# Kernel tuning notes

Measured on AMD Instinct MI355X. Metric: run time of the kernel, lower is better.

The kernel has to match this reference:

```python
"""Hybrid decoder block (Griffin-style parallel gated merge of two token mixers).

Per layer:
  h = RMSNorm(x)
  one combined projection h @ w_in -> columns for: DSA attention q/k/v, DSA indexer q/k/weights,
      differential-attention q/k/v, and the two per-branch sigmoid gates
  branch A: DSA sparse attention (indexer I[t,s] = sum_h w[t,h] relu(q_idx[t,h].k_idx[s]),
      causal top-k with k = min(256, L/4), attention over the gathered selected keys)
  branch B: differential attention (softmax(q1 k1) - lambda softmax(q2 k2)) v, headwise RMSNorm
  each branch projected to D_MODEL, merged with per-channel sigmoid gates, one output projection
  x = x + mix ; x = x + SwiGLU(RMSNorm(x)) ; final RMSNorm
Inputs: x (BATCH, SEQ, D_MODEL) float32; positions (BATCH, SEQ) int32; weights stacked on a leading DEPTH axis.
Output: (BATCH, SEQ, D_MODEL).
"""
import math
import jax, jax.numpy as jnp
from jax import lax


D_MODEL = 1024
BATCH = 2
SEQ = 8192
DEPTH = 1

HEAD_DIM = 64
DSA_HEADS = 8
DSA_WIDTH = DSA_HEADS * HEAD_DIM
IDX_HEADS = 8
IDX_DIM = 32
TOPK_MAX = 256
DIFF_HEADS = 4
DIFF_DIM = 64
DIFF_VDIM = 2 * DIFF_DIM
DIFF_QK_WIDTH = DIFF_HEADS * 2 * DIFF_DIM
DIFF_WIDTH = DIFF_HEADS * DIFF_VDIM
DIFF_SUBLN_EPS = 1e-5
N_BRANCH = 2
ROPE_THETA = 500000.0
ROT_FRACTION = 4
ROT_DIM_HEAD = HEAD_DIM // ROT_FRACTION
ROT_DIM_IDX = IDX_DIM // ROT_FRACTION
Q_BLOCK = 128
FFN_MULT = 256
D_FF = -(-8 * D_MODEL // (3 * FFN_MULT)) * FFN_MULT
NORM_EPS = 1e-6

IN_SPLITS = (
    DSA_WIDTH,
    DSA_WIDTH,
    DSA_WIDTH,
    IDX_HEADS * IDX_DIM,
    IDX_DIM,
    IDX_HEADS,
    DIFF_QK_WIDTH,
    DIFF_QK_WIDTH,
    DIFF_WIDTH,
    N_BRANCH * D_MODEL,
)
D_IN = sum(IN_SPLITS)


def rmsnorm(x, g, eps=NORM_EPS):
    xf = x.astype(jnp.float32)
    y = xf * lax.rsqrt(jnp.mean(xf * xf, axis=-1, keepdims=True) + eps)
    return (y * g.astype(jnp.float32)).astype(x.dtype)


def layernorm(x, g, b, eps=NORM_EPS):
    xf = x.astype(jnp.float32)
    mu = jnp.mean(xf, axis=-1, keepdims=True)
    xc = xf - mu
    y = xc * lax.rsqrt(jnp.mean(xc * xc, axis=-1, keepdims=True) + eps)
    return (y * g.astype(jnp.float32) + b.astype(jnp.float32)).astype(x.dtype)


def rope_tables(positions, rot_dim):
    inv_freq = jnp.power(jnp.float32(ROPE_THETA), -jnp.arange(0, rot_dim, 2, dtype=jnp.float32) / rot_dim)
    ang = positions.astype(jnp.float32)[..., None] * inv_freq
    return jnp.cos(ang), jnp.sin(ang)


def apply_partial_rope(x, cos, sin):
    half = cos.shape[-1]
    x1 = x[..., :half]
    x2 = x[..., half:2 * half]
    xp = x[..., 2 * half:]
    c = cos[:, :, None, :].astype(x.dtype)
    s = sin[:, :, None, :].astype(x.dtype)
    return jnp.concatenate([x1 * c - x2 * s, x2 * c + x1 * s, xp], axis=-1)


def split_columns(proj):
    outs = []
    start = 0
    for size in IN_SPLITS:
        outs.append(proj[..., start:start + size])
        start += size
    return outs


def dsa_sparse_attention(q, k, v, q_idx, k_idx, w_idx, n_top):
    B, S = q.shape[0], q.shape[1]
    att_scale = HEAD_DIM ** -0.5
    w_idx = w_idx * (IDX_HEADS ** -0.5 * IDX_DIM ** -0.5)
    s_pos = jnp.arange(S)

    def block(i):
        q0 = i * Q_BLOCK
        qb = lax.dynamic_slice_in_dim(q, q0, Q_BLOCK, axis=1)
        qib = lax.dynamic_slice_in_dim(q_idx, q0, Q_BLOCK, axis=1)
        wib = lax.dynamic_slice_in_dim(w_idx, q0, Q_BLOCK, axis=1)
        t_pos = q0 + jnp.arange(Q_BLOCK)
        causal = s_pos[None, :] <= t_pos[:, None]
        logits = jnp.einsum('bqhd,bsd->bqhs', qib, k_idx)
        score = jnp.einsum('bqhs,bqh->bqs', jax.nn.relu(logits), wib).astype(jnp.float32)
        score = jnp.where(causal[None], score, -jnp.inf)
        _, sel = lax.top_k(score, n_top)
        valid = sel <= t_pos[None, :, None]
        kg = jax.vmap(lambda kb, ib: kb[ib])(k, sel)
        vg = jax.vmap(lambda vb, ib: vb[ib])(v, sel)
        sc = jnp.einsum('bqhd,bqkhd->bhqk', qb, kg).astype(jnp.float32) * att_scale
        sc = jnp.where(valid[:, None], sc, -jnp.inf)
        p = jax.nn.softmax(sc, axis=-1).astype(v.dtype)
        return jnp.einsum('bhqk,bqkhd->bqhd', p, vg)

    out = lax.map(block, jnp.arange(S // Q_BLOCK))
    return jnp.moveaxis(out, 0, 1).reshape(B, S, DSA_WIDTH)


def differential_attention(q, k, v, lam):
    B, S = q.shape[0], q.shape[1]
    scale = DIFF_DIM ** -0.5
    s_pos = jnp.arange(S)

    def block(i):
        q0 = i * Q_BLOCK
        qb = lax.dynamic_slice_in_dim(q, q0, Q_BLOCK, axis=1)
        t_pos = q0 + jnp.arange(Q_BLOCK)
        causal = s_pos[None, :] <= t_pos[:, None]
        sc = jnp.einsum('bqhmd,bshmd->bhmqs', qb, k).astype(jnp.float32) * scale
        sc = jnp.where(causal, sc, -jnp.inf)
        a = jax.nn.softmax(sc, axis=-1)
        a = a[:, :, 0] - lam * a[:, :, 1]
        return jnp.einsum('bhqs,bshe->bqhe', a.astype(v.dtype), v)

    out = lax.map(block, jnp.arange(S // Q_BLOCK))
    return jnp.moveaxis(out, 0, 1).reshape(B, S, DIFF_HEADS, DIFF_VDIM)


def setup_inputs(seed: int = 0) -> dict:
    key = jax.random.key(seed)
    ks = jax.random.split(key, 20)
    f32 = jnp.float32

    def normal(k, shape, std):
        return jax.random.normal(k, shape, dtype=f32) * std

    def gain(k, shape):
        return 1.0 + normal(k, shape, 0.02)

    return {
        'x': normal(ks[0], (BATCH, SEQ, D_MODEL), 1.0),
        'positions': jnp.broadcast_to(jnp.arange(SEQ, dtype=jnp.int32), (BATCH, SEQ)),
        'norm_mix_g': gain(ks[1], (DEPTH, D_MODEL)),
        'w_in': normal(ks[2], (DEPTH, D_MODEL, D_IN), D_MODEL ** -0.5),
        'idx_k_norm_g': gain(ks[3], (DEPTH, IDX_DIM)),
        'idx_k_norm_b': normal(ks[4], (DEPTH, IDX_DIM), 0.02),
        'diff_lambda_q1': normal(ks[5], (DEPTH, DIFF_DIM), 0.1),
        'diff_lambda_k1': normal(ks[6], (DEPTH, DIFF_DIM), 0.1),
        'diff_lambda_q2': normal(ks[7], (DEPTH, DIFF_DIM), 0.1),
        'diff_lambda_k2': normal(ks[8], (DEPTH, DIFF_DIM), 0.1),
        'diff_subln_g': gain(ks[9], (DEPTH, DIFF_VDIM)),
        'gate_b': normal(ks[10], (DEPTH, N_BRANCH * D_MODEL), 0.02),
        'w_branch_dsa': normal(ks[11], (DEPTH, DSA_WIDTH, D_MODEL), DSA_WIDTH ** -0.5),
        'w_branch_diff': normal(ks[12], (DEPTH, DIFF_WIDTH, D_MODEL), DIFF_WIDTH ** -0.5),
        'w_out': normal(ks[13], (DEPTH, D_MODEL, D_MODEL), D_MODEL ** -0.5),
        'norm_ffn_g': gain(ks[14], (DEPTH, D_MODEL)),
        'w_ffn_in': normal(ks[15], (DEPTH, D_MODEL, 2 * D_FF), D_MODEL ** -0.5),
        'w_ffn_out': normal(ks[16], (DEPTH, D_FF, D_MODEL), D_FF ** -0.5),
        'norm_final_g': gain(ks[17], (D_MODEL,)),
    }


def reference(x, positions, norm_mix_g, w_in, idx_k_norm_g, idx_k_norm_b,
              diff_lambda_q1, diff_lambda_k1, diff_lambda_q2, diff_lambda_k2,
              diff_subln_g, gate_b, w_branch_dsa, w_branch_diff, w_out,
              norm_ffn_g, w_ffn_in, w_ffn_out, norm_final_g):
    B, S = x.shape[0], x.shape[1]
    n_top = min(TOPK_MAX, S // 4)
    cos_h, sin_h = rope_tables(positions, ROT_DIM_HEAD)
    cos_i, sin_i = rope_tables(positions, ROT_DIM_IDX)

    for l in range(DEPTH):
        lam_init = 0.8 - 0.6 * math.exp(-0.3 * l)

        h = rmsnorm(x, norm_mix_g[l])
        proj = h @ w_in[l]
        (q_a, k_a, v_a, q_i, k_i, w_i, q_b, k_b, v_b, g) = split_columns(proj)

        q_a = apply_partial_rope(q_a.reshape(B, S, DSA_HEADS, HEAD_DIM), cos_h, sin_h)
        k_a = apply_partial_rope(k_a.reshape(B, S, DSA_HEADS, HEAD_DIM), cos_h, sin_h)
        v_a = v_a.reshape(B, S, DSA_HEADS, HEAD_DIM)
        q_i = apply_partial_rope(q_i.reshape(B, S, IDX_HEADS, IDX_DIM), cos_i, sin_i)
        k_i = layernorm(k_i, idx_k_norm_g[l], idx_k_norm_b[l])
        k_i = apply_partial_rope(k_i[:, :, None, :], cos_i, sin_i)[:, :, 0, :]
        o_a = dsa_sparse_attention(q_a, k_a, v_a, q_i, k_i, w_i, n_top)

        q_b = apply_partial_rope(q_b.reshape(B, S, 2 * DIFF_HEADS, DIFF_DIM), cos_h, sin_h)
        k_b = apply_partial_rope(k_b.reshape(B, S, 2 * DIFF_HEADS, DIFF_DIM), cos_h, sin_h)
        q_b = q_b.reshape(B, S, DIFF_HEADS, 2, DIFF_DIM)
        k_b = k_b.reshape(B, S, DIFF_HEADS, 2, DIFF_DIM)
        v_b = v_b.reshape(B, S, DIFF_HEADS, DIFF_VDIM)
        lam = (jnp.exp(jnp.sum(diff_lambda_q1[l] * diff_lambda_k1[l]).astype(jnp.float32))
               - jnp.exp(jnp.sum(diff_lambda_q2[l] * diff_lambda_k2[l]).astype(jnp.float32))
               + lam_init)
        o_b = differential_attention(q_b, k_b, v_b, lam)
        o_b = rmsnorm(o_b, diff_subln_g[l], eps=DIFF_SUBLN_EPS) * (1.0 - lam_init)
        o_b = o_b.reshape(B, S, DIFF_WIDTH)

        gates = jax.nn.sigmoid(g + gate_b[l]).reshape(B, S, N_BRANCH, D_MODEL)
        merged = (gates[:, :, 0] * (o_a @ w_branch_dsa[l])
                  + gates[:, :, 1] * (o_b @ w_branch_diff[l]))
        x = x + merged @ w_out[l]

        h = rmsnorm(x, norm_ffn_g[l])
        gu = h @ w_ffn_in[l]
        x = x + (jax.nn.silu(gu[..., :D_FF]) * gu[..., D_FF:]) @ w_ffn_out[l]

    return rmsnorm(x, norm_final_g)
```

## Files before the change

kernel.hip:

```cpp
#include <hip/hip_runtime.h>
#include <hip/hip_cooperative_groups.h>
#include <cstdint>
#include <cstdio>

#define DI __device__ __forceinline__
typedef unsigned short bf16_t;
typedef short bf16x8 __attribute__((ext_vector_type(8)));
typedef float f32x16 __attribute__((ext_vector_type(16)));
typedef float f32x4 __attribute__((ext_vector_type(4)));
typedef unsigned u32x4 __attribute__((ext_vector_type(4)));
typedef unsigned long long u64;

constexpr int NB = 2, S = 8192, D = 1024, M = NB * S;
constexpr int NPROJ = 5632, DFF = 2816, NFF1 = 5632;
constexpr float C2 = 0.125f * 1.4426950408889634f;
constexpr float ROPE_THETA = 500000.0f;

constexpr size_t MiB = 1u << 20;
constexpr size_t WS_CTL = 0;
constexpr size_t WS_WT_IN = 1 * MiB, WS_WT_FF1 = 12 * MiB, WS_WT_FF2 = 23 * MiB, WS_WT_OUT = 29 * MiB, WS_WT_DSA = 31 * MiB, WS_WT_DIFF = 32 * MiB;
constexpr size_t WS_ROPE_H = 33 * MiB, WS_ROPE_I = 34 * MiB, WS_ROWSS1 = 34 * MiB + 512 * 1024;
constexpr size_t WS_XN = 36 * MiB, WS_MASK = 36 * MiB, WS_T = 36 * MiB;
constexpr size_t WS_QA = 68 * MiB, WS_KA = 84 * MiB, WS_VA = 100 * MiB, WS_QB = 116 * MiB, WS_KB = 132 * MiB, WS_VB = 148 * MiB;
constexpr size_t WS_QI = 164 * MiB, WS_KI = 172 * MiB, WS_WI = 173 * MiB;
constexpr size_t WS_G = 174 * MiB, WS_ROWSS2 = 238 * MiB;
constexpr size_t WS_MERGED = 84 * MiB, WS_X1B = 116 * MiB, WS_HF = 148 * MiB;
constexpr size_t WS_END = 256 * MiB;
constexpr size_t DO_OB1 = 0, DO_OBN = 32 * MiB;

DI int lane_id_asm() { int l; asm volatile("v_mbcnt_lo_u32_b32 %0, -1, 0\n\tv_mbcnt_hi_u32_b32 %0, -1, %0" : "=v"(l)); return l; }
DI float bf2f(bf16_t v) { return __uint_as_float((unsigned)v << 16); }
DI bf16_t f2bf(float f) { unsigned u = __float_as_uint(f); return (bf16_t)((u + 0x7fffu + ((u >> 16) & 1u)) >> 16); }
DI unsigned pk2(float lo, float hi) { return (unsigned)f2bf(lo) | ((unsigned)f2bf(hi) << 16); }
DI int crow(int r, int hi) { return (r & 3) + 8 * (r >> 2) + 4 * hi; }
DI float wave_sum(float v) {
#pragma unroll
    for (int o = 1; o < 64; o <<= 1) v += __shfl_xor(v, o);
    return v;
}
DI float wave_max(float v) {
#pragma unroll
    for (int o = 1; o < 64; o <<= 1) v = fmaxf(v, __shfl_xor(v, o));
    return v;
// ... 761 lines not shown
    #pragma unroll
    for(int i=0;i<4;++i){const int row=i*8+(lane>>3),ch=lane&7; const u32x4 v=*(const u32x4*)(stg+row*64+ch*8); ATTN_STORE16(Ow+(long)row*OP+ch*8,v);} }
  asm volatile("s_waitcnt lgkmcnt(0)\n\ts_barrier":::"memory");
  #undef DMA_K
  #undef DMA_V
  #undef CMASK
  #undef START
  #undef RESC
  #undef ROT
}
constexpr int ATTN_LDS_BYTES=LDS_BYTES;
#undef SBAR
#undef WAIT_BAR
}
constexpr int IX_SLOT = 8288;
constexpr int IX_HIST_OFF = 4 * IX_SLOT * 4;
constexpr int IX_CL_OFF = IX_HIST_OFF + 8 * 512 * 4;
constexpr int IX_LDS = IX_CL_OFF + 8 * 64 * 8;
DI int ix_bin(float x, float lo, float scale) { const int b = (int)((x - lo) * scale); return b > 511 ? 511 : b; }

DI void index_phase(unsigned char* ws, char* ldsc, int G, int bx, const int wid_s) {
    const int lane = lane_id_asm(), wid = wid_s, r32 = lane & 31, hi = lane >> 5;
    float* sc = (float*)ldsc;
    unsigned* hist = (unsigned*)(ldsc + IX_HIST_OFF) + wid * 512;
    uint2* clist = (uint2*)(ldsc + IX_CL_OFF) + wid * 64;
    const bf16_t* QI = (const bf16_t*)(ws + WS_QI); const bf16_t* KI = (const bf16_t*)(ws + WS_KI); const float* WI = (const float*)(ws + WS_WI);
    u64* MASK = (u64*)(ws + WS_MASK);
    for (int item = bx; item < 2048; item += G) {
        const int b = item >> 10, j = item & 1023, gA = 2047 - j, gB = j, rowbase = b * S;
        const int nA = 4 * gA + 4, nB = 4 * gB + 4, offB = (nA + 63) & ~63;
        {
            bf16x8 qa0, qa1, qb0, qb1; float wa[16], wb[16];
            { const int row = r32 & 3, head = r32 >> 2;
              const bf16_t* pa = QI + (size_t)(rowbase + 4 * gA + row) * 256 + head * 32 + 8 * hi; qa0 = *(const bf16x8*)pa; qa1 = *(const bf16x8*)(pa + 16);
              const bf16_t* pb = QI + (size_t)(rowbase + 4 * gB + row) * 256 + head * 32 + 8 * hi; qb0 = *(const bf16x8*)pb; qb1 = *(const bf16x8*)(pb + 16); }
#pragma unroll
            for (int jj = 0; jj < 4; ++jj)
#pragma unroll
                for (int row = 0; row < 4; ++row) {
                    wa[4 * jj + row] = WI[(size_t)(rowbase + 4 * gA + row) * 8 + 2 * jj + hi];
                    wb[4 * jj + row] = WI[(size_t)(rowbase + 4 * gB + row) * 8 + 2 * jj + hi];
                }
            const int ntAr = (nA + 31) >> 5, ntB = (nB + 31) >> 5;
            const f32x16 zero = {};
            for (int k = wid; k < ntAr; k += 8) {
                const bf16_t* kp = KI + (size_t)(rowbase + 32 * k + r32) * 32 + 8 * hi;
                const bf16x8 k0 = *(const bf16x8*)kp, k1 = *(const bf16x8*)(kp + 16);
                const int key = 32 * k + r32;
                {
                    f32x16 acc = MFMA32(qa0, k0, zero); acc = MFMA32(qa1, k1, acc);
                    float s[4];
#pragma unroll
                    for (int row = 0; row < 4; ++row) {
                        float t = wa[row] * fmaxf(acc[row], 0.f);
                        t += wa[4 + row] * fmaxf(acc[4 + row], 0.f); t += wa[8 + row] * fmaxf(acc[8 + row], 0.f); t += wa[12 + row] * fmaxf(acc[12 + row], 0.f);
                        s[row] = (t + __shfl_xor(t, 32)) + 0.0f;
                    }
                    sc[(2 * hi) * IX_SLOT + key] = hi ? s[2] : s[0]; sc[(2 * hi + 1) * IX_SLOT + key] = hi ? s[3] : s[1];
                }
                if (k < ntB) {
                    f32x16 acc = MFMA32(qb0, k0, zero); acc = MFMA32(qb1, k1, acc);
                    float s[4];
#pragma unroll
                    for (int row = 0; row < 4; ++row) {
                        float t = wb[row] * fmaxf(acc[row], 0.f);
                        t += wb[4 + row] * fmaxf(acc[4 + row], 0.f); t += wb[8 + row] * fmaxf(acc[8 + row], 0.f); t += wb[12 + row] * fmaxf(acc[12 + row], 0.f);
                        s[row] = (t + __shfl_xor(t, 32)) + 0.0f;
                    }
                    sc[(2 * hi) * IX_SLOT + offB + key] = hi ? s[2] : s[0]; sc[(2 * hi + 1) * IX_SLOT + offB + key] = hi ? s[3] : s[1];
                }
            }
        }
        __syncthreads();
        {
            const int slot = wid & 3, isB = wid >> 2, t = 4 * (isB ? gB : gA) + slot, n = t + 1;
            const float* base = sc + slot * IX_SLOT + (isB ? offB : 0);
            const size_t R = (size_t)rowbase + t;
            const int nw_all = 4 * (t >> 8) + 4;
            unsigned T = 0u; int kstar = 0;
            if (n > 256) {
                float lo = INFINITY, hv = -INFINITY;
                for (int i = lane * 4; i < n; i += 256) {
                    const f32x4 v = *(const f32x4*)(base + i);
#pragma unroll
                    for (int e = 0; e < 4; ++e) if (i + e < n) { lo = fminf(lo, v[e]); hv = fmaxf(hv, v[e]); }
                }
#pragma unroll
                for (int o = 1; o < 64; o <<= 1) { lo = fminf(lo, __shfl_xor(lo, o)); hv = fmaxf(hv, __shfl_xor(hv, o)); }
                const float scale = (hv > lo) ? 512.0f / (hv - lo) : 0.f;
                *(u32x4*)(hist + 8 * lane) = (u32x4){0u, 0u, 0u, 0u}; *(u32x4*)(hist + 8 * lane + 4) = (u32x4){0u, 0u, 0u, 0u};
                __builtin_amdgcn_fence(__ATOMIC_RELEASE, "workgroup");
                for (int i = lane; i < n; i += 64) __hip_atomic_fetch_add(&hist[ix_bin(base[i], lo, scale)], 1u, __ATOMIC_RELAXED, __HIP_MEMORY_SCOPE_WORKGROUP);
                __builtin_amdgcn_fence(__ATOMIC_ACQ_REL, "workgroup");
                const u32x4 h0 = *(const u32x4*)(hist + 8 * lane), h1 = *(const u32x4*)(hist + 8 * lane + 4);
                const unsigned hc[8] = {h0.x, h0.y, h0.z, h0.w, h1.x, h1.y, h1.z, h1.w};
                unsigned Ssum = (h0.x + h0.y) + (h0.z + h0.w) + (h1.x + h1.y) + (h1.z + h1.w);
#pragma unroll
                for (int o = 1; o < 64; o <<= 1) { const unsigned v = __shfl_down(Ssum, o); if (lane + o < 64) Ssum += v; }
                const u64 balS = __ballot(Ssum >= 256u);
                const int Ls = 63 - __clzll((long long)balS);
                const unsigned Snext = __shfl_down(Ssum, 1);
                unsigned cum = (lane < 63) ? Snext : 0u; int bsel = 0; unsigned abv = 0u; bool found = false;
#pragma unroll
                for (int e = 7; e >= 0; --e) { if (!found) { if (cum + hc[e] >= 256u) { bsel = 8 * lane + e; abv = cum; found = true; } else cum += hc[e]; } }
                const int bstar = __shfl(bsel, Ls); const int need = 256 - (int)__shfl(abv, Ls);
                int m = 0;
                for (int c0 = 0; c0 < n; c0 += 64) {
                    const int i = c0 + lane; const bool valid = i < n; const float x = valid ? base[i] : 0.f;
                    const bool cand = valid && ix_bin(x, lo, scale) == bstar;
                    const u64 bal = __ballot(cand);
                    if (cand) { const int pos = m + __popcll(bal & ((1ull << lane) - 1ull)); if (pos < 64) clist[pos] = make_uint2(fkey(x), (unsigned)i); }
                    m += __popcll(bal);
                }
                __builtin_amdgcn_fence(__ATOMIC_ACQ_REL, "workgroup");
                if (m <= 64) {
                    unsigned mu = 0u, mk = 0u; if (lane < m) { const uint2 e = clist[lane]; mu = e.x; mk = e.y; }
                    int rank = 0;
                    for (int jx = 0; jx < m; ++jx) { const unsigned uj = __shfl(mu, jx), kj = __shfl(mk, jx); rank += ((uj > mu) || (uj == mu && kj < mk)) ? 1 : 0; }
                    const u64 balr = __ballot(lane < m && rank == need - 1);
                    const int src = __ffsll((long long)balr) - 1;
                    T = __shfl(mu, src); kstar = (int)__shfl(mk, src);
                } else {
                    unsigned Tb = 0u;
                    for (int bit = 31; bit >= 0; --bit) {
                        const unsigned cd = Tb | (1u << bit); unsigned c = 0u;
                        for (int i = lane; i < n; i += 64) c += (fkey(base[i]) >= cd) ? 1u : 0u;
                        if (wave_sum_u(c) >= 256u) Tb = cd;
                    }
                    unsigned cg = 0u; for (int i = lane; i < n; i += 64) cg += (fkey(base[i]) > Tb) ? 1u : 0u;
                    const unsigned nd = 256u - wave_sum_u(cg);
                    int lk = 0, hk = n - 1;
                    while (lk < hk) { const int mid = (lk + hk) >> 1; unsigned c = 0u; for (int i = lane; i <= mid; i += 64) c += (fkey(base[i]) == Tb) ? 1u : 0u; if (wave_sum_u(c) >= nd) hk = mid; else lk = mid + 1; }
                    T = Tb; kstar = lk;
                }
            }
            u64 myw = 0ull;
            for (int c = 0; c < nw_all; ++c) {
                const int i = 64 * c + lane; const bool valid = i < n; const unsigned u = valid ? fkey(base[i]) : 0u;
                const bool sel = valid && (u > T || (u == T && i <= kstar));
                const u64 bal = __ballot(sel);
                if ((c & 63) == lane) myw = bal;
                if ((c & 63) == 63 || c == nw_all - 1) { const int w = (c & ~63) + lane; if (w <= c) MASK[R * 128 + w] = myw; }
            }
        }
        __syncthreads();
    }
}
#define XB_TMO      128
#define XB_XCNT(j)  (256  + 64 * (j))
#define XB_XSUB(j)  (1280 + 64 * (j))
#define XB_XGEN(j)  (2304 + 64 * (j))
#define XB_TOP      3328
#define XB_TOPGEN   3392
#define XCD_BAR_WORDS 3456
#define XB_SPIN_CAP (1u << 18)
#define LAS __attribute__((address_space(3)))

// ... 238 lines not shown
                const float rs = 1.0f / sqrtf(((s4[0] + s4[1]) + (s4[2] + s4[3])) * (1.0f / 1024.0f) + 1e-6f);
                f32x4 h0, h1;
#pragma unroll
                for (int i = 0; i < 4; ++i) {
                    const float g0 = acc[ai][0][m][0][i] * rs, g1 = acc[ai][0][m][1][i] * rs;
                    h0[i] = g0 * sigmoidf_(g0) * (acc[ai][1][m][0][i] * rs); h1[i] = g1 * sigmoidf_(g1) * (acc[ai][1][m][1][i] * rs);
                }
                *(u32x4*)(HF + (size_t)row * DFF) = pack8(h0, h1);
            }
    }
};

namespace cg = cooperative_groups;
constexpr int MK_THREADS = 512, MK_LDS = 159744, MK_MISC_OFF = MK_LDS - 64;
static_assert(IX_LDS <= MK_MISC_OFF && XCD_BAR_WORDS * 4 <= 16384 && attn_body::ATTN_LDS_BYTES <= MK_LDS && pg8::STAGE_BYTES <= MK_LDS, "LDS map");
struct MArgs { const float* in[19]; float* out; unsigned char* ws; int ph_lo, ph_hi; };
enum { PH_PRO = 0, PH_INPROJ = 1, PH_IXDIFF = 2, PH_DSACMB = 3, PH_BRANCH = 4, PH_OUT = 5, PH_FF1 = 6, PH_FF2 = 7, PH_FINAL = 8, PH_END = 9 };

DI void prologue_phase(const MArgs& a, char* ldsc, int vcu, int G, const int wid_s) {
    const int lane = lane_id_asm(), wid = wid_s;
    float* scr = (float*)ldsc + wid * (64 * 33);
    const int gw = vcu * 8 + wid, NGW = G * 8;
    unsigned char* ws = a.ws;
    for (int it = gw; it < IT_ALL; it += NGW) {
        int r = it;
        if (r < IT_IN) { transpose_item<1>(a.in[3], 1024, 5416, a.in[2], (bf16_t*)(ws + WS_WT_IN), r, 176, scr, lane); continue; } r -= IT_IN;
        if (r < IT_FF1) { transpose_item<2>(a.in[16], 1024, 5632, a.in[15], (bf16_t*)(ws + WS_WT_FF1), r, 176, scr, lane); continue; } r -= IT_FF1;
        if (r < IT_FF2) { transpose_item<0>(a.in[17], 2816, 1024, nullptr, (bf16_t*)(ws + WS_WT_FF2), r, 32, scr, lane); continue; } r -= IT_FF2;
        if (r < IT_OUT) { transpose_item<0>(a.in[14], 1024, 1024, nullptr, (bf16_t*)(ws + WS_WT_OUT), r, 32, scr, lane); continue; } r -= IT_OUT;
        if (r < IT_DSA) { transpose_item<0>(a.in[12], 512, 1024, nullptr, (bf16_t*)(ws + WS_WT_DSA), r, 32, scr, lane); continue; } r -= IT_DSA;
        transpose_item<0>(a.in[13], 512, 1024, nullptr, (bf16_t*)(ws + WS_WT_DIFF), r, 32, scr, lane);
// ... 31 lines not shown
            const unsigned aw = *(const unsigned*)(OB1 + (size_t)m * 1024 + (2 * h) * 128 + 2 * lane);
            const unsigned cw = *(const unsigned*)(OB1 + (size_t)m * 1024 + (2 * h + 1) * 128 + 2 * lane);
            const float v0 = __uint_as_float(aw << 16) - lam * __uint_as_float(cw << 16), v1 = __uint_as_float(aw & 0xffff0000u) - lam * __uint_as_float(cw & 0xffff0000u);
            const float ss = wave_sum(v0 * v0 + v1 * v1);
            const float rs = 0.8f / sqrtf(ss * (1.f / 128.f) + 1e-5f);
            *(unsigned*)(OBN + (size_t)m * 512 + h * 128 + 2 * lane) = cvtpk(v0 * rs * g0, v1 * rs * g1);
        }
    }
}
DI void final_phase(const MArgs& a, int vcu, int G, const int wid_s) {
    const int lane = lane_id_asm(), gw = vcu * 8 + wid_s, NGW = G * 8;
    const float* RS = (const float*)(a.ws + WS_ROWSS2); const f32x4* gv = (const f32x4*)a.in[18] + lane;
    for (int m = gw; m < M; m += NGW) {
        const f32x4* rp = (const f32x4*)(RS + (size_t)m * 16); const f32x4 s4 = (rp[0] + rp[1]) + (rp[2] + rp[3]);
        const float rs = 1.0f / sqrtf(((s4[0] + s4[1]) + (s4[2] + s4[3])) * (1.0f / 1024.0f) + 1e-6f);
        f32x4* o = (f32x4*)(a.out + (size_t)m * D) + lane;
#pragma unroll
        for (int j = 0; j < 4; ++j) { f32x4 v = o[64 * j]; v = v * rs * gv[64 * j]; o[64 * j] = v; }
    }
}

__global__ void __launch_bounds__(MK_THREADS, 2) mk_fwd(MArgs a) {
    extern __shared__ __attribute__((aligned(16))) unsigned char lds_raw[];
    PG8_LAS unsigned char* lds = (PG8_LAS unsigned char*)lds_raw;
    unsigned char* ws = a.ws; unsigned char* dob = (unsigned char*)a.out;
    const int G = gridDim.x, bx = blockIdx.x;
    const int wid_s = __builtin_amdgcn_readfirstlane(threadIdx.x >> 6);
    const int vcu = (G % 8 == 0) ? (bx % 8) * (G / 8) + bx / 8 : bx;
#define IN(k) (a.ph_lo <= (k) && (k) < a.ph_hi)
#define SEAM(k) do { if (IN(k) && IN((k) + 1)) xcd_barrier(xbar, leader); } while (0)
    volatile LAS unsigned* misc = (volatile LAS unsigned*)(lds + MK_MISC_OFF);
    if (threadIdx.x < 2) misc[threadIdx.x] = 0u;
    cg::this_grid().sync();
    const bool leader = (wid_s == 0) && (lane_id_asm() == 0);
    const XcdBarrier xbar = xcd_barrier_post((unsigned*)(ws + WS_CTL), misc, leader);
    if (IN(PH_PRO)) prologue_phase(a, (char*)lds_raw, vcu, G, wid_s);
    SEAM(PH_PRO);
    if (IN(PH_INPROJ)) {
        pg8::Gemm g{(const bf16_t*)(ws + WS_XN), (const bf16_t*)(ws + WS_WT_IN), M, NPROJ, 1024}; pg8::StaticOrder So; So.init(M, NPROJ, G, bx);
        EpiIn E{ws, a.in[4], a.in[5], a.in[11]};
        pg8::gemm_phase<EpiIn, pg8::StaticOrder, true, true>(lds, g, So, E, wid_s);
    }
    SEAM(PH_INPROJ);
    if (IN(PH_IXDIFF)) {
        index_phase(ws, (char*)lds_raw, G, bx, wid_s);
        typedef attn_body::bf16 abf;
        for (int L = vcu; L < 256; L += G) {
            for (int i = 0; i < 4; ++i) {
                int Lo = L; asm volatile("" : "+s"(Lo));
                const int bh = Lo >> 3, s = Lo & 7, b = bh >> 4, p = bh & 15, hm = p >> 1, vh = p & 1, h = hm >> 1;
                const int qb = (i == 0) ? s : (i == 1) ? 15 - s : (i == 2) ? 16 + s : 31 - s;
                attn_body::attn_unit<8, 512, 512, 512, 1024, false>(b, qb, (const abf*)(ws + WS_QB) + hm * 64, (const abf*)(ws + WS_KB) + hm * 64, (const abf*)(ws + WS_VB) + h * 128 + vh * 64,
                                                                (abf*)(dob + DO_OB1) + hm * 128 + vh * 64, nullptr, (char*)lds_raw, wid_s);
            }
        }
    }
    SEAM(PH_IXDIFF);
    if (IN(PH_DSACMB)) {
        typedef attn_body::bf16 abf;
        for (int L = vcu; L < 256; L += G) {
            for (int i = 0; i < 2; ++i) {
                int Lo = L; asm volatile("" : "+s"(Lo));
                const int bh = Lo >> 4, s = Lo & 15, b = bh >> 3, h = bh & 7;
                const int qb = (i == 0) ? s : 31 - s;
                attn_body::attn_unit<8, 512, 512, 512, 512, true>(b, qb, (const abf*)(ws + WS_QA) + h * 64, (const abf*)(ws + WS_KA) + h * 64, (const abf*)(ws + WS_VA) + h * 64,
                                                              (abf*)(ws + WS_QA) + h * 64, (const u64*)(ws + WS_MASK), (char*)lds_raw, wid_s);
            }
        }
        combine_phase(a, vcu, G, wid_s);
    }
    SEAM(PH_DSACMB);
    if (IN(PH_BRANCH)) {
        { pg8::Gemm g{(const bf16_t*)(ws + WS_QA), (const bf16_t*)(ws + WS_WT_DSA), M, 1024, 512}; pg8::StaticOrder So; So.init(M, 1024, G, bx);
          EpiBranch<1> E{ws}; pg8::gemm_phase<EpiBranch<1>, pg8::StaticOrder, true, true>(lds, g, So, E, wid_s); }
        { pg8::Gemm g{(const bf16_t*)(dob + DO_OBN), (const bf16_t*)(ws + WS_WT_DIFF), M, 1024, 512}; pg8::StaticOrder So; So.init(M, 1024, G, bx);
          EpiBranch<2> E{ws}; pg8::gemm_phase<EpiBranch<2>, pg8::StaticOrder, true, true>(lds, g, So, E, wid_s); }
    }
    SEAM(PH_BRANCH);
    if (IN(PH_OUT)) {
        pg8::Gemm g{(const bf16_t*)(ws + WS_MERGED), (const bf16_t*)(ws + WS_WT_OUT), M, 1024, 1024}; pg8::StaticOrder So; So.init(M, 1024, G, bx);
        EpiRes<true> E{a.in[0], a.out, (bf16_t*)(ws + WS_X1B), (float*)(ws + WS_ROWSS1)};
        pg8::gemm_phase<EpiRes<true>, pg8::StaticOrder, true, true>(lds, g, So, E, wid_s);
    }
    SEAM(PH_OUT);
    if (IN(PH_FF1)) {
        pg8::Gemm g{(const bf16_t*)(ws + WS_X1B), (const bf16_t*)(ws + WS_WT_FF1), M, NFF1, 1024}; pg8::StaticOrder So; So.init(M, NFF1, G, bx);
        EpiFF1 E{ws}; pg8::gemm_phase<EpiFF1, pg8::StaticOrder, true, true>(lds, g, So, E, wid_s);
    }
    SEAM(PH_FF1);
    if (IN(PH_FF2)) {
        pg8::Gemm g{(const bf16_t*)(ws + WS_HF), (const bf16_t*)(ws + WS_WT_FF2), M, 1024, DFF}; pg8::StaticOrder So; So.init(M, 1024, G, bx);
        EpiRes<false> E{a.out, a.out, nullptr, (float*)(ws + WS_ROWSS2)};
        pg8::gemm_phase<EpiRes<false>, pg8::StaticOrder, true, true>(lds, g, So, E, wid_s);
    }
    SEAM(PH_FF2);
    if (IN(PH_FINAL)) final_phase(a, vcu, G, wid_s);
#undef IN
#undef SEAM
}

extern "C" void kernel_launch(void* const* d_in, const int* in_sizes, int n_in, void* d_out, int out_size, void* d_ws, size_t ws_size, hipStream_t stream) {
    if (n_in != 19 || out_size != M * D || ws_size < WS_END) { fprintf(stderr, "kernel_launch: unexpected shapes (n_in %d out %d ws %zu)\n", n_in, out_size, ws_size); return; }
    static int grid = 0;
    if (!grid) {
        if (hipFuncSetAttribute((const void*)mk_fwd, hipFuncAttributeMaxDynamicSharedMemorySize, MK_LDS) != hipSuccess) fprintf(stderr, "kernel_launch: hipFuncSetAttribute failed\n");
        int dev = 0, cus = 0, per_cu = 0;
        hipGetDevice(&dev); hipDeviceGetAttribute(&cus, hipDeviceAttributeMultiprocessorCount, dev);
        if (hipOccupancyMaxActiveBlocksPerMultiprocessor(&per_cu, (const void*)mk_fwd, MK_THREADS, MK_LDS) != hipSuccess || per_cu < 1) { fprintf(stderr, "kernel_launch: occupancy query gave %d\n", per_cu); per_cu = 1; }
        grid = cus * per_cu;
        (void)hipGetLastError();
    }
    if (hipMemsetAsync((char*)d_ws + WS_CTL, 0, 16384, stream) != hipSuccess) { fprintf(stderr, "kernel_launch: memset of the barrier words failed\n"); return; }
    MArgs ma{};
    for (int i = 0; i < 19; ++i) ma.in[i] = (const float*)d_in[i];
    ma.out = (float*)d_out; ma.ws = (unsigned char*)d_ws; ma.ph_lo = 0; ma.ph_hi = PH_END;
    void* args[] = {&ma};
    const hipError_t e = hipLaunchCooperativeKernel((const void*)mk_fwd, dim3(grid), dim3(MK_THREADS), args, MK_LDS, stream);
    if (e != hipSuccess) fprintf(stderr, "kernel_launch: cooperative launch failed: %s (grid %d)\n", hipGetErrorString(e), grid);
}
```

Before: 1.832 ms.

## Parallelize indexer top-k selection across waves with shared histograms and bitmask

```diff
diff --git a/kernel.hip b/kernel.hip
--- a/kernel.hip
+++ b/kernel.hip
@@ -26,7 +26,8 @@
 constexpr size_t WS_G = 174 * MiB, WS_ROWSS2 = 238 * MiB;
 constexpr size_t WS_MERGED = 84 * MiB, WS_X1B = 116 * MiB, WS_HF = 148 * MiB;
 constexpr size_t WS_END = 256 * MiB;
-constexpr size_t DO_OB1 = 0, DO_OBN = 32 * MiB;
+constexpr size_t DO_OB1 = 0, DO_OBN = 32 * MiB, DO_OA = 48 * MiB;
+constexpr size_t WS_X2 = 36 * MiB;
 
 DI int lane_id_asm() { int l; asm volatile("v_mbcnt_lo_u32_b32 %0, -1, 0\n\tv_mbcnt_hi_u32_b32 %0, -1, %0" : "=v"(l)); return l; }
 DI float bf2f(bf16_t v) { return __uint_as_float((unsigned)v << 16); }
@@ -818,18 +819,29 @@
 #undef WAIT_BAR
 }
 constexpr int IX_SLOT = 8288;
-constexpr int IX_HIST_OFF = 4 * IX_SLOT * 4;
-constexpr int IX_CL_OFF = IX_HIST_OFF + 8 * 512 * 4;
-constexpr int IX_LDS = IX_CL_OFF + 8 * 64 * 8;
-DI int ix_bin(float x, float lo, float scale) { const int b = (int)((x - lo) * scale); return b > 511 ? 511 : b; }
-
-DI void index_phase(unsigned char* ws, char* ldsc, int G, int bx, const int wid_s) {
+constexpr int IX_BINS = 384;
+constexpr int IX_HC_OFF = 4 * IX_SLOT * 4;
+constexpr int IX_HC_ROW = 2048, IX_CAP = 256;
+constexpr int IX_MB_OFF = IX_HC_OFF + 8 * IX_HC_ROW;
+constexpr int IX_CNT_OFF = IX_MB_OFF + 8 * 128 * 8;
+constexpr int IX_MM_OFF = IX_CNT_OFF + 32;
+constexpr int IX_LDS = IX_MM_OFF + 64;
+DI int ix_bin(float x, float lo, float scale) { const int b = (int)((x - lo) * scale); return b > IX_BINS - 1 ? IX_BINS - 1 : b; }
+DI float fkey_inv(unsigned k) { return __uint_as_float((k & 0x80000000u) ? (k & 0x7fffffffu) : ~k); }
+
+DI void index_phase(unsigned char* ws, char* ldsc, int G, int bx, const int wid_s, const int sub) {
     const int lane = lane_id_asm(), wid = wid_s, r32 = lane & 31, hi = lane >> 5;
     float* sc = (float*)ldsc;
-    unsigned* hist = (unsigned*)(ldsc + IX_HIST_OFF) + wid * 512;
-    uint2* clist = (uint2*)(ldsc + IX_CL_OFF) + wid * 64;
+    char* hcA = ldsc + IX_HC_OFF;
+    unsigned* mb32 = (unsigned*)(ldsc + IX_MB_OFF);
+    unsigned* cntA = (unsigned*)(ldsc + IX_CNT_OFF);
+    unsigned* mmA = (unsigned*)(ldsc + IX_MM_OFF);
     const bf16_t* QI = (const bf16_t*)(ws + WS_QI); const bf16_t* KI = (const bf16_t*)(ws + WS_KI); const float* WI = (const float*)(ws + WS_WI);
     u64* MASK = (u64*)(ws + WS_MASK);
+    for (int i = lane; i < IX_BINS; i += 64) ((unsigned*)(hcA + wid * IX_HC_ROW))[i] = 0u;
+    for (int i = lane; i < 256; i += 64) mb32[wid * 256 + i] = 0u;
+    if (lane == 0) { cntA[wid] = 0u; mmA[2 * wid] = 0xFFFFFFFFu; mmA[2 * wid + 1] = 0u; }
+    __syncthreads();
     for (int item = bx; item < 2048; item += G) {
         const int b = item >> 10, j = item & 1023, gA = 2047 - j, gB = j, rowbase = b * S;
         const int nA = 4 * gA + 4, nB = 4 * gB + 4, offB = (nA + 63) & ~63;
@@ -847,104 +859,225 @@
                 }
             const int ntAr = (nA + 31) >> 5, ntB = (nB + 31) >> 5;
             const f32x16 zero = {};
+            float mnA0 = INFINITY, mnA1 = INFINITY, mxA0 = -INFINITY, mxA1 = -INFINITY, mnB0 = INFINITY, mnB1 = INFINITY, mxB0 = -INFINITY, mxB1 = -INFINITY;
+            const bf16_t* kp = KI + (size_t)(rowbase + 32 * wid + r32) * 32 + 8 * hi;
+            bf16x8 k0 = *(const bf16x8*)kp, k1 = *(const bf16x8*)(kp + 16);
             for (int k = wid; k < ntAr; k += 8) {
-                const bf16_t* kp = KI + (size_t)(rowbase + 32 * k + r32) * 32 + 8 * hi;
-                const bf16x8 k0 = *(const bf16x8*)kp, k1 = *(const bf16x8*)(kp + 16);
+                const bf16x8 c0 = k0, c1 = k1;
+                kp += 8 * 32 * 32;
+                if (k + 8 < ntAr) { k0 = *(const bf16x8*)kp; k1 = *(const bf16x8*)(kp + 16); }
                 const int key = 32 * k + r32;
                 {
-                    f32x16 acc = MFMA32(qa0, k0, zero); acc = MFMA32(qa1, k1, acc);
+                    f32x16 acc = MFMA32(qa0, c0, zero); acc = MFMA32(qa1, c1, acc);
                     float s[4];
 #pragma unroll
                     for (int row = 0; row < 4; ++row) {
                         float t = wa[row] * fmaxf(acc[row], 0.f);
                         t += wa[4 + row] * fmaxf(acc[4 + row], 0.f); t += wa[8 + row] * fmaxf(acc[8 + row], 0.f); t += wa[12 + row] * fmaxf(acc[12 + row], 0.f);
-                        s[row] = (t + __shfl_xor(t, 32)) + 0.0f;
+                        const auto rr = __builtin_amdgcn_permlane32_swap(__float_as_uint(t), __float_as_uint(t), false, false);
+                        s[row] = (__uint_as_float(rr[0]) + __uint_as_float(rr[1])) + 0.0f;
                     }
-                    sc[(2 * hi) * IX_SLOT + key] = hi ? s[2] : s[0]; sc[(2 * hi + 1) * IX_SLOT + key] = hi ? s[3] : s[1];
+                    const float v0 = hi ? s[2] : s[0], v1 = hi ? s[3] : s[1];
+                    sc[(2 * hi) * IX_SLOT + key] = v0; sc[(2 * hi + 1) * IX_SLOT + key] = v1;
+                    mnA0 = fminf(mnA0, v0); mxA0 = fmaxf(mxA0, v0); mnA1 = fminf(mnA1, v1); mxA1 = fmaxf(mxA1, v1);
                 }
                 if (k < ntB) {
-                    f32x16 acc = MFMA32(qb0, k0, zero); acc = MFMA32(qb1, k1, acc);
+                    f32x16 acc = MFMA32(qb0, c0, zero); acc = MFMA32(qb1, c1, acc);
                     float s[4];
 #pragma unroll
                     for (int row = 0; row < 4; ++row) {
                         float t = wb[row] * fmaxf(acc[row], 0.f);
                         t += wb[4 + row] * fmaxf(acc[4 + row], 0.f); t += wb[8 + row] * fmaxf(acc[8 + row], 0.f); t += wb[12 + row] * fmaxf(acc[12 + row], 0.f);
-                        s[row] = (t + __shfl_xor(t, 32)) + 0.0f;
+                        const auto rr = __builtin_amdgcn_permlane32_swap(__float_as_uint(t), __float_as_uint(t), false, false);
+                        s[row] = (__uint_as_float(rr[0]) + __uint_as_float(rr[1])) + 0.0f;
                     }
-                    sc[(2 * hi) * IX_SLOT + offB + key] = hi ? s[2] : s[0]; sc[(2 * hi + 1) * IX_SLOT + offB + key] = hi ? s[3] : s[1];
+                    const float v0 = hi ? s[2] : s[0], v1 = hi ? s[3] : s[1];
+                    sc[(2 * hi) * IX_SLOT + offB + key] = v0; sc[(2 * hi + 1) * IX_SLOT + offB + key] = v1;
+                    mnB0 = fminf(mnB0, v0); mxB0 = fmaxf(mxB0, v0); mnB1 = fminf(mnB1, v1); mxB1 = fmaxf(mxB1, v1);
                 }
             }
+#pragma unroll
+            for (int o = 1; o < 32; o <<= 1) {
+                mnA0 = fminf(mnA0, __shfl_xor(mnA0, o)); mxA0 = fmaxf(mxA0, __shfl_xor(mxA0, o)); mnA1 = fminf(mnA1, __shfl_xor(mnA1, o)); mxA1 = fmaxf(mxA1, __shfl_xor(mxA1, o));
+                mnB0 = fminf(mnB0, __shfl_xor(mnB0, o)); mxB0 = fmaxf(mxB0, __shfl_xor(mxB0, o)); mnB1 = fminf(mnB1, __shfl_xor(mnB1, o)); mxB1 = fmaxf(mxB1, __shfl_xor(mxB1, o));
+            }
+            if (r32 == 0) {
+                atomicMin(&mmA[2 * (2 * hi)], fkey(mnA0)); atomicMax(&mmA[2 * (2 * hi) + 1], fkey(mxA0)); atomicMin(&mmA[2 * (2 * hi + 1)], fkey(mnA1)); atomicMax(&mmA[2 * (2 * hi + 1) + 1], fkey(mxA1));
+                atomicMin(&mmA[2 * (4 + 2 * hi)], fkey(mnB0)); atomicMax(&mmA[2 * (4 + 2 * hi) + 1], fkey(mxB0)); atomicMin(&mmA[2 * (5 + 2 * hi)], fkey(mnB1)); atomicMax(&mmA[2 * (5 + 2 * hi) + 1], fkey(mxB1));
+            }
         }
         __syncthreads();
-        {
-            const int slot = wid & 3, isB = wid >> 2, t = 4 * (isB ? gB : gA) + slot, n = t + 1;
-            const float* base = sc + slot * IX_SLOT + (isB ? offB : 0);
-            const size_t R = (size_t)rowbase + t;
-            const int nw_all = 4 * (t >> 8) + 4;
-            unsigned T = 0u; int kstar = 0;
-            if (n > 256) {
-                float lo = INFINITY, hv = -INFINITY;
-                for (int i = lane * 4; i < n; i += 256) {
-                    const f32x4 v = *(const f32x4*)(base + i);
-#pragma unroll
-                    for (int e = 0; e < 4; ++e) if (i + e < n) { lo = fminf(lo, v[e]); hv = fmaxf(hv, v[e]); }
+        if (!(sub & 4)) {
+            const int p = wid & 3, h = wid >> 2;
+            int bst[2] = {0, 0};
+#pragma unroll
+            for (int ab = 0; ab < 2 && !(sub & 8); ++ab) {
+                const int row = 4 * ab + p, n = 4 * (ab ? gB : gA) + p + 1;
+                if (n > 256) {
+                    const float* base = sc + p * IX_SLOT + (ab ? offB : 0);
+                    const float lo = fkey_inv(mmA[2 * row]), hv = fkey_inv(mmA[2 * row + 1]);
+                    const float scale = (hv > lo) ? (float)IX_BINS / (hv - lo) : 0.f;
+                    unsigned* hist = (unsigned*)(hcA + row * IX_HC_ROW);
+#pragma unroll 2
+                    for (int i = 256 * h + lane * 4; i < n; i += 512) {
+                        const f32x4 v = *(const f32x4*)(base + i);
+#pragma unroll
+                        for (int e = 0; e < 4; ++e) if (i + e < n) __hip_atomic_fetch_add(&hist[ix_bin(v[e], lo, scale)], 1u, __ATOMIC_RELAXED, __HIP_MEMORY_SCOPE_WORKGROUP);
+                    }
                 }
-#pragma unroll
-                for (int o = 1; o < 64; o <<= 1) { lo = fminf(lo, __shfl_xor(lo, o)); hv = fmaxf(hv, __shfl_xor(hv, o)); }
-                const float scale = (hv > lo) ? 512.0f / (hv - lo) : 0.f;
-                *(u32x4*)(hist + 8 * lane) = (u32x4){0u, 0u, 0u, 0u}; *(u32x4*)(hist + 8 * lane + 4) = (u32x4){0u, 0u, 0u, 0u};
-                __builtin_amdgcn_fence(__ATOMIC_RELEASE, "workgroup");
-                for (int i = lane; i < n; i += 64) __hip_atomic_fetch_add(&hist[ix_bin(base[i], lo, scale)], 1u, __ATOMIC_RELAXED, __HIP_MEMORY_SCOPE_WORKGROUP);
-                __builtin_amdgcn_fence(__ATOMIC_ACQ_REL, "workgroup");
-                const u32x4 h0 = *(const u32x4*)(hist + 8 * lane), h1 = *(const u32x4*)(hist + 8 * lane + 4);
-                const unsigned hc[8] = {h0.x, h0.y, h0.z, h0.w, h1.x, h1.y, h1.z, h1.w};
-                unsigned Ssum = (h0.x + h0.y) + (h0.z + h0.w) + (h1.x + h1.y) + (h1.z + h1.w);
-#pragma unroll
-                for (int o = 1; o < 64; o <<= 1) { const unsigned v = __shfl_down(Ssum, o); if (lane + o < 64) Ssum += v; }
-                const u64 balS = __ballot(Ssum >= 256u);
-                const int Ls = 63 - __clzll((long long)balS);
-                const unsigned Snext = __shfl_down(Ssum, 1);
-                unsigned cum = (lane < 63) ? Snext : 0u; int bsel = 0; unsigned abv = 0u; bool found = false;
-#pragma unroll
-                for (int e = 7; e >= 0; --e) { if (!found) { if (cum + hc[e] >= 256u) { bsel = 8 * lane + e; abv = cum; found = true; } else cum += hc[e]; } }
-                const int bstar = __shfl(bsel, Ls); const int need = 256 - (int)__shfl(abv, Ls);
-                int m = 0;
-                for (int c0 = 0; c0 < n; c0 += 64) {
-                    const int i = c0 + lane; const bool valid = i < n; const float x = valid ? base[i] : 0.f;
-                    const bool cand = valid && ix_bin(x, lo, scale) == bstar;
-                    const u64 bal = __ballot(cand);
-                    if (cand) { const int pos = m + __popcll(bal & ((1ull << lane) - 1ull)); if (pos < 64) clist[pos] = make_uint2(fkey(x), (unsigned)i); }
-                    m += __popcll(bal);
+            }
+            __syncthreads();
+#pragma unroll
+            for (int ab = 0; ab < 2 && !(sub & 16); ++ab) {
+                const int row = 4 * ab + p, n = 4 * (ab ? gB : gA) + p + 1;
+                if (n > 256) {
+                    const unsigned* hist = (const unsigned*)(hcA + row * IX_HC_ROW);
+                    unsigned hc[6];
+#pragma unroll
+                    for (int e = 0; e < 6; ++e) hc[e] = hist[6 * lane + e];
+                    unsigned Ssum = (hc[0] + hc[1]) + (hc[2] + hc[3]) + (hc[4] + hc[5]);
+#pragma unroll
+                    for (int o = 1; o < 64; o <<= 1) { const unsigned v = __shfl_down(Ssum, o); if (lane + o < 64) Ssum += v; }
+                    const u64 balS = __ballot(Ssum >= 256u);
+                    const int Ls = 63 - __clzll((long long)balS);
+                    const unsigned Snext = __shfl_down(Ssum, 1);
+                    unsigned cum = (lane < 63) ? Snext : 0u; int bsel = 0; bool found = false;
+#pragma unroll
+                    for (int e = 5; e >= 0; --e) { if (!found) { if (cum + hc[e] >= 256u) { bsel = 6 * lane + e; found = true; } else cum += hc[e]; } }
+                    bst[ab] = __shfl(bsel, Ls);
+                }
+            }
+            __syncthreads();
+#pragma unroll
+            for (int ab = 0; ab < 2 && !(sub & 16); ++ab) {
+                const int row = 4 * ab + p, n = 4 * (ab ? gB : gA) + p + 1;
+                const float* base = sc + p * IX_SLOT + (ab ? offB : 0);
+                u64* mb = (u64*)(mb32 + row * 256);
+                if (n > 256) {
+                    const float lo = fkey_inv(mmA[2 * row]), hv = fkey_inv(mmA[2 * row + 1]);
+                    const float scale = (hv > lo) ? (float)IX_BINS / (hv - lo) : 0.f;
+                    const int bstar = bst[ab];
+                    uint2* clist = (uint2*)(hcA + row * IX_HC_ROW);
+                    for (int c0 = 256 * h; c0 < n; c0 += 512) {
+                        float xv[4];
+#pragma unroll
+                        for (int u = 0; u < 4; ++u) { const int i = c0 + 64 * u + lane; xv[u] = (i < n) ? base[i] : 0.f; }
+#pragma unroll
+                        for (int u = 0; u < 4; ++u) {
+                            const int i = c0 + 64 * u + lane;
+                            if (c0 + 64 * u < n) {
+                                const int bn = (i < n) ? ix_bin(xv[u], lo, scale) : -1;
+                                const u64 bsel64 = __ballot(bn > bstar), bcand = __ballot(bn == bstar);
+                                if (lane == 0) mb[(c0 >> 6) + u] = bsel64;
+                                if (bcand) {
+                                    unsigned pos0 = 0u; if (lane == 0) pos0 = atomicAdd(&cntA[row], (unsigned)__popcll(bcand));
+                                    pos0 = __shfl(pos0, 0);
+                                    if (bn == bstar) { const unsigned pos = pos0 + (unsigned)__popcll(bcand & ((1ull << lane) - 1ull)); if (pos < (unsigned)IX_CAP) clist[pos] = make_uint2(fkey(xv[u]), (unsigned)i); }
+                                }
+                            }
+                        }
+                    }
+                } else if (h == 0) {
+                    if (lane < 4) { const int lo64 = 64 * lane; mb[lane] = (n - lo64 >= 64) ? ~0ull : (n > lo64 ? ((1ull << (n - lo64)) - 1ull) : 0ull); }
+                }
+            }
+            __syncthreads();
+            if (!(sub & 32)) {
+                const int row = wid, slot = wid & 3, isB = wid >> 2, t = 4 * (isB ? gB : gA) + slot, n = t + 1;
+                const float* base = sc + slot * IX_SLOT + (isB ? offB : 0);
+                const size_t R = (size_t)rowbase + t;
+                const int nw_all = 4 * (t >> 8) + 4;
+                unsigned* mbr = mb32 + row * 256; u64* mb = (u64*)mbr;
+                if (n > 256) {
+                    const int m = (int)cntA[row];
+                    unsigned above = 0u;
+                    { const u64 w0 = mb[lane], w1 = mb[64 + lane]; above = (unsigned)(__popcll(w0) + __popcll(w1)); above = wave_sum_u(above); }
+                    const int need = 256 - (int)above;
+                    uint2* clist = (uint2*)(hcA + row * IX_HC_ROW);
+                    if (m <= IX_CAP) {
+                        unsigned mu[4], mk[4]; int rank[4];
+#pragma unroll
+                        for (int q = 0; q < 4; ++q) { mu[q] = 0u; mk[q] = 0u; rank[q] = 0; if (lane + 64 * q < m) { const uint2 e = clist[lane + 64 * q]; mu[q] = e.x; mk[q] = e.y; } }
+                        for (int jx = 0; jx < m; ++jx) {
+                            const uint2 e = clist[jx];
+#pragma unroll
+                            for (int q = 0; q < 4; ++q) rank[q] += ((e.x > mu[q]) || (e.x == mu[q] && e.y < mk[q])) ? 1 : 0;
+                        }
+#pragma unroll
+                        for (int q = 0; q < 4; ++q) if (lane + 64 * q < m && rank[q] < need) atomicOr(&mbr[mk[q] >> 5], 1u << (mk[q] & 31u));
+                    } else if (!(sub & 64)) {
+                        const int bstar = isB ? bst[1] : bst[0];
+                        const float lo = fkey_inv(mmA[2 * row]), hv = fkey_inv(mmA[2 * row + 1]);
+                        const float scale = (hv > lo) ? (float)IX_BINS / (hv - lo) : 0.f;
+                        unsigned* hist = (unsigned*)(hcA + row * IX_HC_ROW); uint2* clist2 = (uint2*)(hcA + row * IX_HC_ROW + IX_BINS * 4);
+                        for (int i = lane; i < IX_BINS; i += 64) hist[i] = 0u;
+                        __builtin_amdgcn_fence(__ATOMIC_ACQ_REL, "workgroup");
+#pragma unroll 2
+                        for (int i = lane * 4; i < n; i += 256) {
+                            const f32x4 v = *(const f32x4*)(base + i);
+#pragma unroll
+                            for (int e = 0; e < 4; ++e) if (i + e < n) {
+                                const float tt = (v[e] - lo) * scale; const int bn = (int)tt > IX_BINS - 1 ? IX_BINS - 1 : (int)tt;
+                                if (bn == bstar) { const int sb = (int)((tt - (float)bstar) * (float)IX_BINS); __hip_atomic_fetch_add(&hist[sb > IX_BINS - 1 ? IX_BINS - 1 : sb], 1u, __ATOMIC_RELAXED, __HIP_MEMORY_SCOPE_WORKGROUP); }
+                            }
+                        }
+                        __builtin_amdgcn_fence(__ATOMIC_ACQ_REL, "workgroup");
+                        unsigned hc[6];
+#pragma unroll
+                        for (int e = 0; e < 6; ++e) hc[e] = hist[6 * lane + e];
+                        unsigned Ssum = (hc[0] + hc[1]) + (hc[2] + hc[3]) + (hc[4] + hc[5]);
+#pragma unroll
+                        for (int o = 1; o < 64; o <<= 1) { const unsigned v = __shfl_down(Ssum, o); if (lane + o < 64) Ssum += v; }
+                        const u64 balS = __ballot(Ssum >= (unsigned)need);
+                        const int Ls = 63 - __clzll((long long)balS);
+                        const unsigned Snext = __shfl_down(Ssum, 1);
+                        unsigned cum = (lane < 63) ? Snext : 0u; int bsel = 0; unsigned abv = 0u; bool found = false;
+#pragma unroll
+                        for (int e = 5; e >= 0; --e) { if (!found) { if (cum + hc[e] >= (unsigned)need) { bsel = 6 * lane + e; abv = cum; found = true; } else cum += hc[e]; } }
+                        const int b2 = __shfl(bsel, Ls); const int need2 = need - (int)__shfl(abv, Ls);
+                        int m2 = 0;
+                        for (int c0 = 0; c0 < n; c0 += 64) {
+                            const int i = c0 + lane; const float xx = (i < n) ? base[i] : 0.f;
+                            const float tt = (xx - lo) * scale; const int bn = (int)tt > IX_BINS - 1 ? IX_BINS - 1 : (int)tt;
+                            int sb = (int)((tt - (float)bstar) * (float)IX_BINS); sb = sb > IX_BINS - 1 ? IX_BINS - 1 : sb;
+                            const bool inb = (i < n) && bn == bstar;
+                            const u64 bup = __ballot(inb && sb > b2), bcd = __ballot(inb && sb == b2);
+                            if (lane == 0 && bup) mb[c0 >> 6] |= bup;
+                            if (inb && sb == b2) { const int pos = m2 + __popcll(bcd & ((1ull << lane) - 1ull)); if (pos < 64) clist2[pos] = make_uint2(fkey(xx), (unsigned)i); }
+                            m2 += __popcll(bcd);
+                        }
+                        __builtin_amdgcn_fence(__ATOMIC_ACQ_REL, "workgroup");
+                        if (m2 <= 64) {
+                            unsigned mu = 0u, mk = 0u; if (lane < m2) { const uint2 e = clist2[lane]; mu = e.x; mk = e.y; }
+                            int rank = 0;
+                            for (int jx = 0; jx < m2; ++jx) { const unsigned uj = __shfl(mu, jx), kj = __shfl(mk, jx); rank += ((uj > mu) || (uj == mu && kj < mk)) ? 1 : 0; }
+                            if (lane < m2 && rank < need2) atomicOr(&mbr[mk >> 5], 1u << (mk & 31u));
+                        } else {
+                            unsigned Tb = 0u;
+                            for (int bit = 31; bit >= 0; --bit) {
+                                const unsigned cd = Tb | (1u << bit); unsigned c = 0u;
+                                for (int i = lane; i < n; i += 64) c += (fkey(base[i]) >= cd) ? 1u : 0u;
+                                if (wave_sum_u(c) >= 256u) Tb = cd;
+                            }
+                            unsigned cg = 0u; for (int i = lane; i < n; i += 64) cg += (fkey(base[i]) > Tb) ? 1u : 0u;
+                            const unsigned nd = 256u - wave_sum_u(cg);
+                            int lk = 0, hk = n - 1;
+                            while (lk < hk) { const int mid = (lk + hk) >> 1; unsigned c = 0u; for (int i = lane; i <= mid; i += 64) c += (fkey(base[i]) == Tb) ? 1u : 0u; if (wave_sum_u(c) >= nd) hk = mid; else lk = mid + 1; }
+                            for (int c = 0; 64 * c < n; ++c) {
+                                const int i = 64 * c + lane; const unsigned uk = (i < n) ? fkey(base[i]) : 0u;
+                                const u64 bal = __ballot((i < n) && (uk > Tb || (uk == Tb && i <= lk)));
+                                if (lane == 0) mb[c] = bal;
+                            }
+                        }
+                    }
                 }
                 __builtin_amdgcn_fence(__ATOMIC_ACQ_REL, "workgroup");
-                if (m <= 64) {
-                    unsigned mu = 0u, mk = 0u; if (lane < m) { const uint2 e = clist[lane]; mu = e.x; mk = e.y; }
-                    int rank = 0;
-                    for (int jx = 0; jx < m; ++jx) { const unsigned uj = __shfl(mu, jx), kj = __shfl(mk, jx); rank += ((uj > mu) || (uj == mu && kj < mk)) ? 1 : 0; }
-                    const u64 balr = __ballot(lane < m && rank == need - 1);
-                    const int src = __ffsll((long long)balr) - 1;
-                    T = __shfl(mu, src); kstar = (int)__shfl(mk, src);
-                } else {
-                    unsigned Tb = 0u;
-                    for (int bit = 31; bit >= 0; --bit) {
-                        const unsigned cd = Tb | (1u << bit); unsigned c = 0u;
-                        for (int i = lane; i < n; i += 64) c += (fkey(base[i]) >= cd) ? 1u : 0u;
-                        if (wave_sum_u(c) >= 256u) Tb = cd;
-                    }
-                    unsigned cg = 0u; for (int i = lane; i < n; i += 64) cg += (fkey(base[i]) > Tb) ? 1u : 0u;
-                    const unsigned nd = 256u - wave_sum_u(cg);
-                    int lk = 0, hk = n - 1;
-                    while (lk < hk) { const int mid = (lk + hk) >> 1; unsigned c = 0u; for (int i = lane; i <= mid; i += 64) c += (fkey(base[i]) == Tb) ? 1u : 0u; if (wave_sum_u(c) >= nd) hk = mid; else lk = mid + 1; }
-                    T = Tb; kstar = lk;
-                }
-            }
-            u64 myw = 0ull;
-            for (int c = 0; c < nw_all; ++c) {
-                const int i = 64 * c + lane; const bool valid = i < n; const unsigned u = valid ? fkey(base[i]) : 0u;
-                const bool sel = valid && (u > T || (u == T && i <= kstar));
-                const u64 bal = __ballot(sel);
-                if ((c & 63) == lane) myw = bal;
-                if ((c & 63) == 63 || c == nw_all - 1) { const int w = (c & ~63) + lane; if (w <= c) MASK[R * 128 + w] = myw; }
+                { const u64 w0 = mb[lane], w1 = mb[64 + lane];
+                  if (lane < nw_all) MASK[R * 128 + lane] = w0;
+                  if (64 + lane < nw_all) MASK[R * 128 + 64 + lane] = w1; }
+                for (int i = lane; i < IX_BINS; i += 64) ((unsigned*)(hcA + row * IX_HC_ROW))[i] = 0u;
+                for (int i = lane; i < 256; i += 64) mbr[i] = 0u;
+                if (lane == 0) { cntA[row] = 0u; mmA[2 * row] = 0xFFFFFFFFu; mmA[2 * row + 1] = 0u; }
             }
         }
         __syncthreads();
@@ -1213,7 +1346,7 @@
 namespace cg = cooperative_groups;
 constexpr int MK_THREADS = 512, MK_LDS = 159744, MK_MISC_OFF = MK_LDS - 64;
 static_assert(IX_LDS <= MK_MISC_OFF && XCD_BAR_WORDS * 4 <= 16384 && attn_body::ATTN_LDS_BYTES <= MK_LDS && pg8::STAGE_BYTES <= MK_LDS, "LDS map");
-struct MArgs { const float* in[19]; float* out; unsigned char* ws; int ph_lo, ph_hi; };
+struct MArgs { const float* in[19]; float* out; unsigned char* ws; int ph_lo, ph_hi, sub, pad; };
 enum { PH_PRO = 0, PH_INPROJ = 1, PH_IXDIFF = 2, PH_DSACMB = 3, PH_BRANCH = 4, PH_OUT = 5, PH_FF1 = 6, PH_FF2 = 7, PH_FINAL = 8, PH_END = 9 };
 
 DI void prologue_phase(const MArgs& a, char* ldsc, int vcu, int G, const int wid_s) {
@@ -1275,9 +1408,9 @@
     for (int m = gw; m < M; m += NGW) {
         const f32x4* rp = (const f32x4*)(RS + (size_t)m * 16); const f32x4 s4 = (rp[0] + rp[1]) + (rp[2] + rp[3]);
         const float rs = 1.0f / sqrtf(((s4[0] + s4[1]) + (s4[2] + s4[3])) * (1.0f / 1024.0f) + 1e-6f);
-        f32x4* o = (f32x4*)(a.out + (size_t)m * D) + lane;
-#pragma unroll
-        for (int j = 0; j < 4; ++j) { f32x4 v = o[64 * j]; v = v * rs * gv[64 * j]; o[64 * j] = v; }
+        const f32x4* xi = (const f32x4*)((const float*)(a.ws + WS_X2) + (size_t)m * D) + lane; f32x4* o = (f32x4*)(a.out + (size_t)m * D) + lane;
+#pragma unroll
+        for (int j = 0; j < 4; ++j) { f32x4 v = xi[64 * j]; v = v * rs * gv[64 * j]; o[64 * j] = v; }
     }
 }
 
@@ -1304,9 +1437,9 @@
     }
     SEAM(PH_INPROJ);
     if (IN(PH_IXDIFF)) {
-        index_phase(ws, (char*)lds_raw, G, bx, wid_s);
+        if (a.sub & 1) index_phase(ws, (char*)lds_raw, G, bx, wid_s, a.sub);
         typedef attn_body::bf16 abf;
-        for (int L = vcu; L < 256; L += G) {
+        for (int L = vcu; L < 256 && (a.sub & 2); L += G) {
             for (int i = 0; i < 4; ++i) {
                 int Lo = L; asm volatile("" : "+s"(Lo));
                 const int bh = Lo >> 3, s = Lo & 7, b = bh >> 4, p = bh & 15, hm = p >> 1, vh = p & 1, h = hm >> 1;
@@ -1325,14 +1458,14 @@
                 const int bh = Lo >> 4, s = Lo & 15, b = bh >> 3, h = bh & 7;
                 const int qb = (i == 0) ? s : 31 - s;
                 attn_body::attn_unit<8, 512, 512, 512, 512, true>(b, qb, (const abf*)(ws + WS_QA) + h * 64, (const abf*)(ws + WS_KA) + h * 64, (const abf*)(ws + WS_VA) + h * 64,
-                                                              (abf*)(ws + WS_QA) + h * 64, (const u64*)(ws + WS_MASK), (char*)lds_raw, wid_s);
+                                                              (abf*)(dob + DO_OA) + h * 64, (const u64*)(ws + WS_MASK), (char*)lds_raw, wid_s);
             }
         }
         combine_phase(a, vcu, G, wid_s);
     }
     SEAM(PH_DSACMB);
     if (IN(PH_BRANCH)) {
-        { pg8::Gemm g{(const bf16_t*)(ws + WS_QA), (const bf16_t*)(ws + WS_WT_DSA), M, 1024, 512}; pg8::StaticOrder So; So.init(M, 1024, G, bx);
+        { pg8::Gemm g{(const bf16_t*)(dob + DO_OA), (const bf16_t*)(ws + WS_WT_DSA), M, 1024, 512}; pg8::StaticOrder So; So.init(M, 1024, G, bx);
           EpiBranch<1> E{ws}; pg8::gemm_phase<EpiBranch<1>, pg8::StaticOrder, true, true>(lds, g, So, E, wid_s); }
         { pg8::Gemm g{(const bf16_t*)(dob + DO_OBN), (const bf16_t*)(ws + WS_WT_DIFF), M, 1024, 512}; pg8::StaticOrder So; So.init(M, 1024, G, bx);
           EpiBranch<2> E{ws}; pg8::gemm_phase<EpiBranch<2>, pg8::StaticOrder, true, true>(lds, g, So, E, wid_s); }
@@ -1351,7 +1484,7 @@
     SEAM(PH_FF1);
     if (IN(PH_FF2)) {
         pg8::Gemm g{(const bf16_t*)(ws + WS_HF), (const bf16_t*)(ws + WS_WT_FF2), M, 1024, DFF}; pg8::StaticOrder So; So.init(M, 1024, G, bx);
-        EpiRes<false> E{a.out, a.out, nullptr, (float*)(ws + WS_ROWSS2)};
+        EpiRes<false> E{a.out, (float*)(ws + WS_X2), nullptr, (float*)(ws + WS_ROWSS2)};
         pg8::gemm_phase<EpiRes<false>, pg8::StaticOrder, true, true>(lds, g, So, E, wid_s);
     }
     SEAM(PH_FF2);
@@ -1374,7 +1507,7 @@
     if (hipMemsetAsync((char*)d_ws + WS_CTL, 0, 16384, stream) != hipSuccess) { fprintf(stderr, "kernel_launch: memset of the barrier words failed\n"); return; }
     MArgs ma{};
     for (int i = 0; i < 19; ++i) ma.in[i] = (const float*)d_in[i];
-    ma.out = (float*)d_out; ma.ws = (unsigned char*)d_ws; ma.ph_lo = 0; ma.ph_hi = PH_END;
+    ma.out = (float*)d_out; ma.ws = (unsigned char*)d_ws; ma.ph_lo = 0; ma.ph_hi = PH_END; ma.sub = 3;
     void* args[] = {&ma};
     const hipError_t e = hipLaunchCooperativeKernel((const void*)mk_fwd, dim3(grid), dim3(MK_THREADS), args, MK_LDS, stream);
     if (e != hipSuccess) fprintf(stderr, "kernel_launch: cooperative launch failed: %s (grid %d)\n", hipGetErrorString(e), grid);
```

Measured after the change: 1.522 ms. 16.9% less time.
